# Performance work log

Hardware: AMD Instinct MI355X
Metric: run time of the kernel (lower is better)

Reference implementation:

```python
"""Hybrid decoder layer: one sandwich-normalised mixer sub-layer with three parallel branches
(causal multi-scale pooling mixer, chunked gated DeltaNet, 4-head cross-attention into 256
memory tokens). Each branch is Mamba-style widened with a SiLU gate path, projected to D_MODEL,
merged by per-channel sigmoid gates computed from the normalised input, then one output projection.

Inputs:  x (BATCH, SEQ, D_MODEL), mem (BATCH, MEM_LEN, D_MODEL), per-layer parameters stacked on a
leading DEPTH axis.
Output:  (BATCH, SEQ, D_MODEL).
"""
import math
import jax, jax.numpy as jnp
from jax import lax
import numpy as np

D_MODEL = 1024
BATCH = 8
SEQ = 2048
DEPTH = 1

HEAD_DIM = 128
DN_HEADS = D_MODEL // HEAD_DIM
DN_WIDTH = DN_HEADS * HEAD_DIM
POOL_WINDOWS = (2, 4, 8, 16)
POOL_GROUPS = len(POOL_WINDOWS)
POOL_WIDTH = D_MODEL // 2
POOL_GROUP_DIM = POOL_WIDTH // POOL_GROUPS
MEM_LEN = 256
MEM_HEADS = 4
MEM_WIDTH = D_MODEL // 2
MEM_HEAD_DIM = MEM_WIDTH // MEM_HEADS
CONV_WIDTH = 4
CHUNK = 64
N_BRANCH = 3
EPS = 1e-6

IN_SPLITS = (POOL_WIDTH, POOL_WIDTH, DN_WIDTH, DN_WIDTH, DN_WIDTH, DN_HEADS, DN_HEADS,
             DN_WIDTH, MEM_WIDTH, MEM_WIDTH, N_BRANCH * D_MODEL)
IN_WIDTH = int(sum(IN_SPLITS))
IN_OFFSETS = [int(o) for o in np.cumsum(IN_SPLITS)[:-1]]


def rms_norm(x, w):
    xf = x.astype(jnp.float32)
    y = xf * lax.rsqrt(jnp.mean(xf * xf, axis=-1, keepdims=True) + EPS)
    return (y * w.astype(jnp.float32)).astype(x.dtype)


def l2norm(x):
    return x * lax.rsqrt(jnp.sum(x * x, axis=-1, keepdims=True) + EPS)


def pool_mixer(u, mix_w, scale):
    """Causal multi-scale pooling: per group, trailing-window mean minus token, group linear, scale.
    u (B,S,POOL_WIDTH); mix_w (G,GD,GD); scale (POOL_WIDTH,)."""
    B, S, _ = u.shape
    uf = u.astype(jnp.float32)
    c = jnp.cumsum(uf, axis=1)
    t = jnp.arange(1, S + 1, dtype=jnp.float32)[None, :, None]
    outs = []
    for g, w in enumerate(POOL_WINDOWS):
        sl = slice(g * POOL_GROUP_DIM, (g + 1) * POOL_GROUP_DIM)
        cg = c[..., sl]
        prev = jnp.pad(cg, ((0, 0), (w, 0), (0, 0)))[:, :S]
        mean = (cg - prev) / jnp.minimum(t, float(w))
        outs.append(mean - uf[..., sl])
    p = jnp.stack(outs, axis=2).astype(u.dtype)
    m = jnp.einsum('bsgc,gcd->bsgd', p, mix_w).reshape(B, S, POOL_WIDTH)
    return m * scale


def causal_dwconv(x, w):
    """Depthwise causal conv. x (B,S,C), w (K,C)."""
    K, C = w.shape
    return lax.conv_general_dilated(x, w[:, None, :].astype(x.dtype), window_strides=(1,),
                                    padding=[(K - 1, 0)],
                                    dimension_numbers=('NWC', 'WIO', 'NWC'),
                                    feature_group_count=C)


def gated_delta_rule(q, k, v, g, beta):
    """Chunked gated delta rule: S_t = a_t (I - b_t k_t k_t^T) S_{t-1} + b_t k_t v_t^T, o_t = S_t^T q_t.
    q,k,v (B,S,H,D) f32; g (log decay <= 0), beta (B,S,H) f32. Returns (B,S,H,Dv) f32."""
    B, S, H, Dk = q.shape
    Dv = v.shape[-1]
    N = S // CHUNK

    def chunks(t):
        return t.reshape(B, N, CHUNK, H, -1).transpose(0, 3, 1, 2, 4)

    q = chunks(l2norm(q) * (Dk ** -0.5))
    k = chunks(l2norm(k))
    v = chunks(v)
    g = g.reshape(B, N, CHUNK, H).transpose(0, 3, 1, 2)
    beta = beta.reshape(B, N, CHUNK, H).transpose(0, 3, 1, 2)
    gc = jnp.cumsum(g, axis=-1)

    tril = jnp.tril(jnp.ones((CHUNK, CHUNK), dtype=bool))
    stril = jnp.tril(jnp.ones((CHUNK, CHUNK), dtype=bool), k=-1)
    diff = gc[..., :, None] - gc[..., None, :]
    decay = jnp.where(tril, jnp.exp(jnp.where(tril, diff, 0.0)), 0.0)

    kb = k * beta[..., None]
    A = jnp.where(stril, jnp.einsum('bhnid,bhnjd->bhnij', kb, k) * decay, 0.0)
    eye = jnp.eye(CHUNK, dtype=A.dtype)
    T = lax.linalg.triangular_solve(eye + A, jnp.broadcast_to(eye, A.shape),
                                    left_side=True, lower=True, unit_diagonal=True)
    u = jnp.einsum('bhnij,bhnjd->bhnid', T, v * beta[..., None])
    w = jnp.einsum('bhnij,bhnjd->bhnid', T, kb * jnp.exp(gc)[..., None])
    a_qk = jnp.where(tril, jnp.einsum('bhnid,bhnjd->bhnij', q, k) * decay, 0.0)
    qg = q * jnp.exp(gc)[..., None]
    kd = k * jnp.exp(gc[..., -1:] - gc)[..., None]
    glast = jnp.exp(gc[..., -1])

    xs = tuple(jnp.moveaxis(t, 2, 0) for t in (u, w, a_qk, qg, kd, glast))

    def step(state, inp):
        u_n, w_n, a_n, qg_n, kd_n, gl_n = inp
        v_new = u_n - jnp.einsum('bhck,bhkv->bhcv', w_n, state)
        o = jnp.einsum('bhck,bhkv->bhcv', qg_n, state) + jnp.einsum('bhcj,bhjv->bhcv', a_n, v_new)
        state = state * gl_n[..., None, None] + jnp.einsum('bhck,bhcv->bhkv', kd_n, v_new)
        return state, o

    s0 = jnp.zeros((B, H, Dk, Dv), dtype=jnp.float32)
    _, o = lax.scan(step, s0, xs)
    return o.transpose(1, 0, 3, 2, 4).reshape(B, S, H, Dv)


def memory_attention(qm, mem_n, w_kv):
    """4-head cross-attention from sequence queries into memory tokens. qm (B,S,MEM_WIDTH)."""
    B, S, _ = qm.shape
    kv = mem_n @ w_kv
    km, vm = jnp.split(kv, 2, axis=-1)
    q = qm.reshape(B, S, MEM_HEADS, MEM_HEAD_DIM)
    km = km.reshape(B, -1, MEM_HEADS, MEM_HEAD_DIM)
    vm = vm.reshape(B, -1, MEM_HEADS, MEM_HEAD_DIM)
    s = jnp.einsum('bshd,bmhd->bhsm', q, km).astype(jnp.float32) * (MEM_HEAD_DIM ** -0.5)
    p = jax.nn.softmax(s, axis=-1).astype(vm.dtype)
    return jnp.einsum('bhsm,bmhd->bshd', p, vm).reshape(B, S, MEM_WIDTH)


def hybrid_layer(x, mem, pre_norm_w, mem_norm_w, w_in, conv_w, a_log, dt_bias, dn_norm_w,
                 pool_mix_w, pool_scale, w_mem_kv, w_proj_pool, w_proj_delta, w_proj_mem,
                 w_out, post_norm_w):
    B, S, D = x.shape
    h = rms_norm(x, pre_norm_w)
    proj = h @ w_in
    (xa, za, qd, kd, vd, a_raw, b_raw, zd, qm, zm, gate_raw) = jnp.split(proj, IN_OFFSETS, axis=-1)

    ya = pool_mixer(xa, pool_mix_w, pool_scale) * jax.nn.silu(za)

    qkv = jax.nn.silu(causal_dwconv(jnp.concatenate([qd, kd, vd], axis=-1), conv_w))
    qd, kd, vd = jnp.split(qkv, 3, axis=-1)
    shp = (B, S, DN_HEADS, HEAD_DIM)
    g = -jnp.exp(a_log.astype(jnp.float32)) * jax.nn.softplus(
        a_raw.astype(jnp.float32) + dt_bias.astype(jnp.float32))
    beta = jax.nn.sigmoid(b_raw.astype(jnp.float32))
    o = gated_delta_rule(qd.reshape(shp).astype(jnp.float32), kd.reshape(shp).astype(jnp.float32),
                         vd.reshape(shp).astype(jnp.float32), g, beta)
    yb = rms_norm(o, dn_norm_w).reshape(B, S, DN_WIDTH).astype(x.dtype) * jax.nn.silu(zd)

    yc = memory_attention(qm, rms_norm(mem, mem_norm_w), w_mem_kv) * jax.nn.silu(zm)

    gates = jax.nn.sigmoid(gate_raw).reshape(B, S, N_BRANCH, D)
    y = (gates[:, :, 0] * (ya @ w_proj_pool)
         + gates[:, :, 1] * (yb @ w_proj_delta)
         + gates[:, :, 2] * (yc @ w_proj_mem))
    out = y @ w_out
    return x + rms_norm(out, post_norm_w)


def setup_inputs(seed: int = 0) -> dict:
    key = jax.random.key(seed)
    ks = jax.random.split(key, 20)
    L, D = DEPTH, D_MODEL
    f32 = jnp.float32

    def nrm(k, shape, fan_in):
        return jax.random.normal(k, shape, f32) * (fan_in ** -0.5)

    dt = jnp.exp(jax.random.uniform(ks[8], (L, DN_HEADS), f32, math.log(1e-3), math.log(1e-1)))
    return {
        "x": jax.random.normal(ks[0], (BATCH, SEQ, D), f32),
        "mem": jax.random.normal(ks[1], (BATCH, MEM_LEN, D), f32),
        "pre_norm_w": 1.0 + 0.05 * jax.random.normal(ks[2], (L, D), f32),
        "mem_norm_w": 1.0 + 0.05 * jax.random.normal(ks[3], (L, D), f32),
        "w_in": nrm(ks[4], (L, D, IN_WIDTH), D),
        "conv_w": nrm(ks[5], (L, CONV_WIDTH, 3 * DN_WIDTH), CONV_WIDTH),
        "a_log": jnp.log(jax.random.uniform(ks[6], (L, DN_HEADS), f32, 1.0, 16.0)),
        "dt_bias": dt + jnp.log(-jnp.expm1(-dt)),
        "dn_norm_w": 1.0 + 0.05 * jax.random.normal(ks[7], (L, HEAD_DIM), f32),
        "pool_mix_w": nrm(ks[9], (L, POOL_GROUPS, POOL_GROUP_DIM, POOL_GROUP_DIM), POOL_GROUP_DIM),
        "pool_scale": 1.0 + 0.1 * jax.random.normal(ks[10], (L, POOL_WIDTH), f32),
        "w_mem_kv": nrm(ks[11], (L, D, 2 * MEM_WIDTH), D),
        "w_proj_pool": nrm(ks[12], (L, POOL_WIDTH, D), POOL_WIDTH),
        "w_proj_delta": nrm(ks[13], (L, DN_WIDTH, D), DN_WIDTH),
        "w_proj_mem": nrm(ks[14], (L, MEM_WIDTH, D), MEM_WIDTH),
        "w_out": nrm(ks[15], (L, D, D), D),
        "post_norm_w": 1.0 + 0.05 * jax.random.normal(ks[16], (L, D), f32),
    }


def reference(x, mem, pre_norm_w, mem_norm_w, w_in, conv_w, a_log, dt_bias, dn_norm_w,
              pool_mix_w, pool_scale, w_mem_kv, w_proj_pool, w_proj_delta, w_proj_mem,
              w_out, post_norm_w):
    for l in range(DEPTH):
        x = hybrid_layer(x, mem, pre_norm_w[l], mem_norm_w[l], w_in[l], conv_w[l], a_log[l],
                         dt_bias[l], dn_norm_w[l], pool_mix_w[l], pool_scale[l], w_mem_kv[l],
                         w_proj_pool[l], w_proj_delta[l], w_proj_mem[l], w_out[l], post_norm_w[l])
    return x
```

## Files before the change

### kernel.hip

```cpp
#include <hip/hip_runtime.h>
#include <hip/hip_cooperative_groups.h>
#include <cstdio>
#include <cstdint>
namespace cg = cooperative_groups;

#ifndef MK_PER_PHASE
#define MK_PER_PHASE 0
#endif

#define LAS __attribute__((address_space(3)))
typedef unsigned short bf16_t;
typedef short bf16x8 __attribute__((ext_vector_type(8)));
typedef float f32x4 __attribute__((ext_vector_type(4)));
typedef unsigned u32x4 __attribute__((ext_vector_type(4)));
typedef unsigned u32x2 __attribute__((ext_vector_type(2)));

constexpr int DM = 1024, NB = 8, SEQ = 2048, M = NB * SEQ, INW = 9232, MEML = 256;
constexpr float EPS = 1e-6f;
constexpr size_t MiB = 1u << 20;
constexpr size_t WS_WT = 0;
constexpr size_t WS_WKV = 18 * MiB;
constexpr size_t WS_WP = 20 * MiB;
constexpr size_t WS_WD = 21 * MiB;
constexpr size_t WS_WM = 23 * MiB;
// ... 363 lines not shown
            asm volatile("s_waitcnt vmcnt(0)" ::: "memory");
        }
    }
    __syncthreads();
}


struct Args {
    const float *x, *mem, *pre_w, *mem_w, *w_in, *conv_w, *a_log, *dt_bias, *dn_w, *mix_w, *pool_scale, *w_kv, *w_pp, *w_pd, *w_pm, *w_out, *post_w;
    float* out; unsigned char* ws; int ph_lo, ph_hi;
};

__device__ __forceinline__ float wave_sum(float v) {
    v += __builtin_bit_cast(float, __builtin_amdgcn_update_dpp(0, __builtin_bit_cast(int, v), 0xB1, 0xF, 0xF, false));
    v += __builtin_bit_cast(float, __builtin_amdgcn_update_dpp(0, __builtin_bit_cast(int, v), 0x4E, 0xF, 0xF, false));
    v += __builtin_bit_cast(float, __builtin_amdgcn_update_dpp(0, __builtin_bit_cast(int, v), 0x124, 0xF, 0xF, false));
    v += __builtin_bit_cast(float, __builtin_amdgcn_update_dpp(0, __builtin_bit_cast(int, v), 0x128, 0xF, 0xF, false));
    const int vi = __builtin_bit_cast(int, v);
    const float s0 = __builtin_bit_cast(float, __builtin_amdgcn_readlane(vi, 0)), s1 = __builtin_bit_cast(float, __builtin_amdgcn_readlane(vi, 16));
    const float s2 = __builtin_bit_cast(float, __builtin_amdgcn_readlane(vi, 32)), s3 = __builtin_bit_cast(float, __builtin_amdgcn_readlane(vi, 48));
    return (s0 + s1) + (s2 + s3);
}

__device__ __forceinline__ void p0_transpose_item(const float* W, int ldw, int K, bf16_t* WT, LAS float* scr, int kb, int nb, int lane) {
    const int k0 = 64 * kb, n0 = 32 * nb;
    float tv[32];
#pragma unroll
    for (int i = 0; i < 32; ++i) tv[i] = W[(size_t)(k0 + 2 * i + (lane >> 5)) * ldw + n0 + (lane & 31)];
#pragma unroll
    for (int i = 0; i < 32; ++i) scr[(2 * i + (lane >> 5)) * 33 + (lane & 31)] = tv[i];
    LDS_WAIT();
    const int c = lane & 7;
#pragma unroll
    for (int j = 0; j < 4; ++j) { const int n = (lane >> 3) + 8 * j; const LAS float* s = scr + (8 * c) * 33 + n;
        u32x4 o; o.x = pk2(s[0 * 33], s[1 * 33]); o.y = pk2(s[2 * 33], s[3 * 33]); o.z = pk2(s[4 * 33], s[5 * 33]); o.w = pk2(s[6 * 33], s[7 * 33]);
        *(u32x4*)(WT + (size_t)(n0 + n) * K + k0 + 8 * c) = o; }
    LDS_WAIT();
}

__device__ __forceinline__ void p0_prologue(const Args& a, LAS unsigned char* lds) {
    int tid_ = threadIdx.x; asm volatile("" : "+v"(tid_));
    const int tid = tid_, lane = tid & 63, wave = tid >> 6, G = gridDim.x;
    unsigned char* ws = a.ws;
    LAS float* W16 = (LAS float*)lds;
    LAS float* scr = (LAS float*)(lds + 65536 + wave * 8448);
    for (int idx = tid; idx < 4096; idx += 512) { const int i = idx >> 2, q = idx & 3; const int p = ((i >> 8) * 4 + (i & 3)) * 64 + ((i >> 2) & 63);
        *(LAS f32x4*)(W16 + (q * 1024 + p) * 4) = *(const f32x4*)(a.w_in + (size_t)i * INW + 4096 + 4 * q); }
    for (int i = blockIdx.x * 512 + tid; i < M; i += G * 512) ((float*)(ws + WS_ROWSS))[i] = 0.f;
    for (int i = blockIdx.x * 512 + tid; i < M * 8; i += G * 512) ((float*)(ws + WS_SUMSQ))[i] = 0.f;
    __syncthreads();
    const int gw = blockIdx.x * 8 + wave, NGW = G * 8;
    bf16_t* WT = (bf16_t*)(ws + WS_WT);
#define SEG(src, ldw, Kk, Nseg, dst) { const int ni = ((Kk) / 64) * ((Nseg) / 32); if (r < ni) { const int nblk = (Nseg) / 32; p0_transpose_item((src), (ldw), (Kk), (dst), scr, r / nblk, r % nblk, lane); continue; } r -= ni; }
    constexpr int NITEMS = 16 * 288 + 512 + 256 + 512 + 256 + 512 + 32;
    for (int it = gw; it < NITEMS; it += NGW) {
        int r = it;
        SEG(a.w_in + 0, INW, 1024, 512, WT)
        SEG(a.w_in + 5136, INW, 1024, 512, WT + (size_t)512 * 1024)
        SEG(a.w_in + 1024, INW, 1024, 3072, WT + (size_t)1024 * 1024)
        SEG(a.w_in + 512, INW, 1024, 512, WT + (size_t)4096 * 1024)
        SEG(a.w_in + 4112, INW, 1024, 1024, WT + (size_t)4608 * 1024)
        SEG(a.w_in + 5648, INW, 1024, 512, WT + (size_t)5632 * 1024)
        SEG(a.w_in + 6160, INW, 1024, 3072, WT + (size_t)6144 * 1024)
        SEG(a.w_kv, 1024, 1024, 1024, (bf16_t*)(ws + WS_WKV))
        SEG(a.w_pp, 1024, 512, 1024, (bf16_t*)(ws + WS_WP))
        SEG(a.w_pd, 1024, 1024, 1024, (bf16_t*)(ws + WS_WD))
        SEG(a.w_pm, 1024, 512, 1024, (bf16_t*)(ws + WS_WM))
        SEG(a.w_out, 1024, 1024, 1024, (bf16_t*)(ws + WS_WOUT))
        SEG(a.mix_w + 0 * 16384, 128, 128, 128, (bf16_t*)(ws + WS_WMIX) + 0 * 16384)
        SEG(a.mix_w + 1 * 16384, 128, 128, 128, (bf16_t*)(ws + WS_WMIX) + 1 * 16384)
        SEG(a.mix_w + 2 * 16384, 128, 128, 128, (bf16_t*)(ws + WS_WMIX) + 2 * 16384)
        SEG(a.mix_w + 3 * 16384, 128, 128, 128, (bf16_t*)(ws + WS_WMIX) + 3 * 16384)
    }
#undef SEG
    f32x4 nwx[4], nwm[4];
#pragma unroll
    for (int j = 0; j < 4; ++j) { nwx[j] = ((const f32x4*)a.pre_w)[lane + 64 * j]; nwm[j] = ((const f32x4*)a.mem_w)[lane + 64 * j]; }
    f32x4 vnx[4];
    {   const int m = gw; const float* src = (m >= M) ? a.mem + (size_t)(m - M) * 1024 : a.x + (size_t)m * 1024;
#pragma unroll
        for (int j = 0; j < 4; ++j) vnx[j] = ((const f32x4*)src)[lane + 64 * j]; }
    for (int m = gw; m < M + NB * MEML; m += NGW) {
        const bool is_mem = m >= M;
        bf16_t* dst = is_mem ? (bf16_t*)(ws + WS_MEMN) + (size_t)(m - M) * 1024 : (bf16_t*)(ws + WS_H) + (size_t)m * 1024;
        f32x4 v[4]; float s = 0.f;
#pragma unroll
        for (int j = 0; j < 4; ++j) { v[j] = vnx[j]; s += (v[j].x * v[j].x + v[j].y * v[j].y) + (v[j].z * v[j].z + v[j].w * v[j].w); }
        {   const int m2 = (m + NGW < M + NB * MEML) ? m + NGW : m; const float* src = (m2 >= M) ? a.mem + (size_t)(m2 - M) * 1024 : a.x + (size_t)m2 * 1024;
#pragma unroll
            for (int j = 0; j < 4; ++j) vnx[j] = ((const f32x4*)src)[lane + 64 * j]; }
        const float rstd = 1.0f / sqrtf(wave_sum(s) * (1.f / 1024.f) + EPS);
#pragma unroll
        for (int j = 0; j < 4; ++j) { const f32x4 wv = is_mem ? nwm[j] : nwx[j]; v[j] = v[j] * rstd * wv;
            u32x2 o; o.x = pk2(v[j].x, v[j].y); o.y = pk2(v[j].z, v[j].w); ((u32x2*)dst)[lane + 64 * j] = o; }
        if (!is_mem) {
            f32x4 acc[4];
#pragma unroll
            for (int q = 0; q < 4; ++q) acc[q] = (f32x4){0.f, 0.f, 0.f, 0.f};
#pragma unroll
            for (int j = 0; j < 4; ++j)
#pragma unroll
                for (int e = 0; e < 4; ++e) { const float xv = v[j][e];
#pragma unroll
                    for (int q = 0; q < 4; ++q) { const f32x4 wv = *(const LAS f32x4*)(W16 + (q * 1024 + (j * 4 + e) * 64 + lane) * 4); acc[q] += xv * wv; } }
            float val = 0.f;
#pragma unroll
            for (int q = 0; q < 4; ++q)
#pragma unroll
                for (int e = 0; e < 4; ++e) { const float t = wave_sum(acc[q][e]); if (lane == q * 4 + e) val = t; }
            if (lane < 8) { const float z = val + a.dt_bias[lane]; const float sp = z > 20.f ? z : log1pf(expf(z));
                ((float*)(ws + WS_G))[(size_t)m * 8 + lane] = -expf(a.a_log[lane]) * sp; }
            else if (lane < 16) ((float*)(ws + WS_BETA))[(size_t)m * 8 + lane - 8] = 1.f / (1.f + expf(-val));
        }
    }
}

__device__ __forceinline__ void chunk_load_raw(const Args& a, int item, u32x4 (&raw)[11], int tid) {
    const int n = item & 31, h = (item >> 5) & 7, b = item >> 8; const int r0 = b * SEQ + 64 * n, gci = b * 32 + n;
    const int ten = tid >> 7, cgp = tid & 15, rg = (tid >> 4) & 7;
    if (tid < 384) {
        const bf16_t* src = (const bf16_t*)(a.ws + WS_QKV) + (size_t)ten * M * 1024 + h * 128 + cgp * 8;
#pragma unroll
        for (int i = 0; i < 11; ++i) { const int rr = 8 * rg - 3 + i;
            if (rr >= 0) raw[i] = *(const u32x4*)(src + (size_t)(r0 + rr) * 1024);
            else if (n > 0) raw[i] = *(const u32x4*)((const bf16_t*)(a.ws + WS_HALO) + ((size_t)(gci - 1) * 3 + (rr + 3)) * 3072 + ten * 1024 + h * 128 + cgp * 8);
            else raw[i] = (u32x4){0u, 0u, 0u, 0u}; }
    }
}
__device__ __forceinline__ void chunk_prep_item(const Args& a, LAS unsigned char* lds, int item, u32x4 (&raw)[11], int item_next, float& gpre, float& bpre) {
    int tid_ = threadIdx.x; asm volatile("" : "+v"(tid_));
    const int tid = tid_, lane = tid & 63, wid = tid >> 6, r16 = lane & 15, qp = lane >> 4;
    const int n = item & 31, h = (item >> 5) & 7, b = item >> 8;
    const int r0 = b * SEQ + 64 * n, gci = b * 32 + n;
    unsigned char* ws = a.ws;
    bf16_t* QKV = (bf16_t*)(ws + WS_QKV);
    LAS bf16_t* Kn = (LAS bf16_t*)(lds);
    LAS bf16_t* Qn = (LAS bf16_t*)(lds + 17408);
    LAS bf16_t* VbT = (LAS bf16_t*)(lds + 34816);
    LAS bf16_t* KbgT = (LAS bf16_t*)(lds + 53248);
    LAS bf16_t* Tb = (LAS bf16_t*)(lds + 71680);
    LAS float* Ap = (LAS float*)(lds + 80896);
    LAS float* gcs = (LAS float*)(lds + 98304);
    LAS float* bts = gcs + 64;
    __syncthreads();
    if (wid == 0) {
        float g = gpre;
        const float bt = bpre;
        if (item_next >= 0) { const int n2 = item_next & 31, h2 = (item_next >> 5) & 7, b2 = item_next >> 8; const int r2 = b2 * SEQ + 64 * n2;
            gpre = ((const float*)(ws + WS_G))[(size_t)(r2 + lane) * 8 + h2]; bpre = ((const float*)(ws + WS_BETA))[(size_t)(r2 + lane) * 8 + h2]; }
#pragma unroll
        for (int o = 1; o < 64; o <<= 1) { const float t = __shfl_up(g, o); if (lane >= o) g += t; }
        gcs[lane] = g; bts[lane] = bt;
        if (lane == 63) ((float*)(ws + WS_GL))[item] = __expf(g);
    }
    __syncthreads();
    u32x4 outA[8];
    const int ten = tid >> 7, cgp = tid & 15, rg = (tid >> 4) & 7;
    if (tid < 384) {
        f32x4 cw[4][2];
#pragma unroll
        for (int j = 0; j < 4; ++j) { const float* cp = a.conv_w + (size_t)j * 3072 + ten * 1024 + h * 128 + cgp * 8; cw[j][0] = *(const f32x4*)cp; cw[j][1] = *(const f32x4*)(cp + 4); }
        float y[8][8];
#pragma unroll
        for (int i = 0; i < 8; ++i) {
#pragma unroll
            for (int e = 0; e < 8; ++e) y[i][e] = 0.f;
#pragma unroll
            for (int j = 0; j < 4; ++j) { const u32x4 rv = raw[i + j];
// ... 128 lines not shown
__device__ __forceinline__ bf16x8 ldA_perm(const LAS bf16_t* p) {
    const u32x2 lo = *(const LAS u32x2*)p, hi = *(const LAS u32x2*)(p + 16);
    u32x4 v; v.x = lo.x; v.y = lo.y; v.z = hi.x; v.w = hi.y; return __builtin_bit_cast(bf16x8, v);
}
__device__ __forceinline__ bf16x8 packB(f32x4 t0, f32x4 t1) {
    u32x4 v; v.x = pk2(t0[0], t0[1]); v.y = pk2(t0[2], t0[3]); v.z = pk2(t1[0], t1[1]); v.w = pk2(t1[2], t1[3]); return __builtin_bit_cast(bf16x8, v);
}
constexpr int SC_W = 0, SC_QG = 18432, SC_AQK = 36864, SC_KDT = 47104, SC_BUF = 67584, SC_RED = 2 * SC_BUF, SC_RSTD = SC_RED + 2048;

__device__ __forceinline__ void scan_load(const Args& a, int bh, int n, u32x4 (&stg)[7]) {
    const int tid = threadIdx.x, b = bh >> 3, h = bh & 7; const int r0 = b * SEQ + 64 * n; const int item = bh * 32 + n;
    const bf16_t* QKV = (const bf16_t*)(a.ws + WS_QKV);
    const int c = tid >> 4, k8 = tid & 15;
#pragma unroll
    for (int i = 0; i < 2; ++i) {
        stg[i] = *(const u32x4*)(QKV + (size_t)M * 1024 + (size_t)(r0 + c + 32 * i) * 1024 + h * 128 + k8 * 8);
        stg[2 + i] = *(const u32x4*)(QKV + (size_t)(r0 + c + 32 * i) * 1024 + h * 128 + k8 * 8);
        stg[4 + i] = *(const u32x4*)(QKV + (size_t)2 * M * 1024 + (size_t)(r0 + c + 32 * i) * 1024 + h * 128 + k8 * 8);
    }
    stg[6] = *(const u32x4*)((const bf16_t*)(a.ws + WS_AQK) + (size_t)item * 4096 + tid * 8);
}
__device__ __forceinline__ void st_perm(LAS unsigned char* rowp  , int a4  , u32x4 v) {
    const int p0 = (a4 & 1) * 16 + (a4 >> 1) * 4;
    u32x2 lo; lo.x = v.x; lo.y = v.y; u32x2 hi; hi.x = v.z; hi.y = v.w;
    *(LAS u32x2*)(rowp + p0 * 2) = lo; *(LAS u32x2*)(rowp + (p0 + 8) * 2) = hi;
}
__device__ __forceinline__ void scan_store(LAS unsigned char* buf, const u32x4 (&stg)[7]) {
    const int tid = threadIdx.x; const int c = tid >> 4, k8 = tid & 15;
#pragma unroll
    for (int i = 0; i < 2; ++i) {
        st_perm(buf + SC_W + ((c + 32 * i) * 144 + (k8 >> 2) * 32) * 2, k8 & 3, stg[i]);
        st_perm(buf + SC_QG + ((c + 32 * i) * 144 + (k8 >> 2) * 32) * 2, k8 & 3, stg[2 + i]);
        const int line = c + 32 * i, k = line * 2 + (k8 >> 3), c8 = k8 & 7;
        st_perm(buf + SC_KDT + (k * 80 + (c8 >> 2) * 32) * 2, c8 & 3, stg[4 + i]);
    }
    { const int cc = tid >> 3, j8 = tid & 7; st_perm(buf + SC_AQK + (cc * 80 + (j8 >> 2) * 32) * 2, j8 & 3, stg[6]); }
}
__device__ __forceinline__ float dpp_add16(float v) {
    v += __builtin_bit_cast(float, __builtin_amdgcn_update_dpp(0, __builtin_bit_cast(int, v), 0xB1, 0xF, 0xF, false));
    v += __builtin_bit_cast(float, __builtin_amdgcn_update_dpp(0, __builtin_bit_cast(int, v), 0x4E, 0xF, 0xF, false));
    v += __builtin_bit_cast(float, __builtin_amdgcn_update_dpp(0, __builtin_bit_cast(int, v), 0x124, 0xF, 0xF, false));
    v += __builtin_bit_cast(float, __builtin_amdgcn_update_dpp(0, __builtin_bit_cast(int, v), 0x128, 0xF, 0xF, false));
    return v;
}
#define LDA128(p) (*(const LAS bf16x8*)(p))

struct ScanSet { u32x4 stg[7]; u32x2 u[4]; float gl; };
__device__ __forceinline__ void scan_load_set(const Args& a, int bh, int n, ScanSet& t, int lane, int wid) {
    scan_load(a, bh, n, t.stg);
#pragma unroll
    for (int ct = 0; ct < 4; ++ct) t.u[ct] = ((const u32x2*)(a.ws + WS_U))[(((size_t)(bh * 32 + n) * 8 + wid) * 4 + ct) * 64 + lane];
    t.gl = ((const float*)(a.ws + WS_GL))[bh * 32 + n];
}
__device__ __forceinline__ void scan_step(const Args& a, LAS unsigned char* lds, int bh, int n, f32x4 (&S)[8], ScanSet& T, float dnw, int lane, int wid, int r16, int qp) {
    const int tid = threadIdx.x, b = bh >> 3, h = bh & 7;
    bf16_t* Y = (bf16_t*)a.out;
    LAS unsigned char* buf = lds + (n & 1) * SC_BUF;
    const float gl = T.gl;
    f32x4 vn[4], o[4];
#pragma unroll
    for (int ct = 0; ct < 4; ++ct) { const u32x2 uu = T.u[ct];
        vn[ct] = (f32x4){bflo(uu.x), bfhi(uu.x), bflo(uu.y), bfhi(uu.y)}; o[ct] = (f32x4){0.f, 0.f, 0.f, 0.f}; }
    __builtin_amdgcn_sched_barrier(0);
    if (n + 1 < 32) scan_load_set(a, bh, n + 1, T, lane, wid);
    __builtin_amdgcn_sched_barrier(0);
    bf16x8 sb[4];
#pragma unroll
    for (int s = 0; s < 4; ++s) sb[s] = packB(S[2 * s], S[2 * s + 1]);
    const LAS bf16_t* Wb = (const LAS bf16_t*)(buf + SC_W); const LAS bf16_t* QGb = (const LAS bf16_t*)(buf + SC_QG);
    const LAS bf16_t* AQb = (const LAS bf16_t*)(buf + SC_AQK); const LAS bf16_t* KDb = (const LAS bf16_t*)(buf + SC_KDT);
    bf16x8 fa[8], fb[8];
#define SB() __builtin_amdgcn_sched_barrier(0)
#define LD_VO2(f, ca, cb, sh) do { _Pragma("unroll") for (int s_ = 0; s_ < 2; ++s_) { \
        f[4 * s_ + 0] = LDA128(Wb + (16 * (ca) + r16) * 144 + 32 * ((sh) + s_) + 8 * qp); f[4 * s_ + 1] = LDA128(Wb + (16 * (cb) + r16) * 144 + 32 * ((sh) + s_) + 8 * qp); \
        f[4 * s_ + 2] = LDA128(QGb + (16 * (ca) + r16) * 144 + 32 * ((sh) + s_) + 8 * qp); f[4 * s_ + 3] = LDA128(QGb + (16 * (cb) + r16) * 144 + 32 * ((sh) + s_) + 8 * qp); } } while (0)
#define MM_VO2(f, ca, cb, sh) do { _Pragma("unroll") for (int s_ = 0; s_ < 2; ++s_) { \
        vn[ca] = MFMA16(f[4 * s_ + 0], sb[(sh) + s_], vn[ca]); vn[cb] = MFMA16(f[4 * s_ + 1], sb[(sh) + s_], vn[cb]); \
        o[ca] = MFMA16(f[4 * s_ + 2], sb[(sh) + s_], o[ca]); o[cb] = MFMA16(f[4 * s_ + 3], sb[(sh) + s_], o[cb]); } } while (0)
#define LD_AQ(f) do { _Pragma("unroll") for (int c_ = 0; c_ < 4; ++c_) { f[c_] = LDA128(AQb + (16 * c_ + r16) * 80 + 8 * qp); f[4 + c_] = LDA128(AQb + (16 * c_ + r16) * 80 + 32 + 8 * qp); } } while (0)
#define MM_AQ(f) do { _Pragma("unroll") for (int c_ = 0; c_ < 4; ++c_) o[c_] = MFMA16(f[c_], vb[0], o[c_]); _Pragma("unroll") for (int c_ = 0; c_ < 4; ++c_) o[c_] = MFMA16(f[4 + c_], vb[1], o[c_]); } while (0)
#define LD_KD(f, k0) do { _Pragma("unroll") for (int c_ = 0; c_ < 4; ++c_) { f[c_] = LDA128(KDb + (16 * ((k0) + c_) + r16) * 80 + 8 * qp); f[4 + c_] = LDA128(KDb + (16 * ((k0) + c_) + r16) * 80 + 32 + 8 * qp); } } while (0)
#define MM_KD(f, k0) do { _Pragma("unroll") for (int c_ = 0; c_ < 4; ++c_) S[(k0) + c_] = MFMA16(f[c_], vb[0], S[(k0) + c_] * gl); _Pragma("unroll") for (int c_ = 0; c_ < 4; ++c_) S[(k0) + c_] = MFMA16(f[4 + c_], vb[1], S[(k0) + c_]); } while (0)
    LD_VO2(fa, 0, 1, 0); LD_VO2(fb, 0, 1, 2); SB();
    MM_VO2(fa, 0, 1, 0); SB(); LD_VO2(fa, 2, 3, 0); SB();
    MM_VO2(fb, 0, 1, 2); SB(); LD_VO2(fb, 2, 3, 2); SB();
    MM_VO2(fa, 2, 3, 0); SB(); LD_AQ(fa); SB();
    MM_VO2(fb, 2, 3, 2); SB(); LD_KD(fb, 0); SB();
    bf16x8 vb[2];
#pragma unroll
    for (int s = 0; s < 2; ++s) vb[s] = packB(vn[2 * s], vn[2 * s + 1]);
    MM_AQ(fa); SB(); LD_KD(fa, 4); SB();
    MM_KD(fb, 0); SB();
    MM_KD(fa, 4); SB();
#undef SB
#undef LD_VO2
#undef MM_VO2
#undef LD_AQ
#undef MM_AQ
#undef LD_KD
#undef MM_KD
    {
        float v16[16];
#pragma unroll
        for (int ct = 0; ct < 4; ++ct)
#pragma unroll
            for (int e = 0; e < 4; ++e) v16[4 * ct + e] = o[ct][e] * o[ct][e];
#define DPPF(x, ctrl) __builtin_bit_cast(float, __builtin_amdgcn_update_dpp(0, __builtin_bit_cast(int, (x)), (ctrl), 0xF, 0xF, false))
        float w8[8], w4[4], w2[2];
        const bool b3 = r16 & 8, b2 = r16 & 4, b1 = r16 & 2, b0 = r16 & 1;
#pragma unroll
        for (int j = 0; j < 8; ++j) { const float keep = b3 ? v16[j + 8] : v16[j], send = b3 ? v16[j] : v16[j + 8]; w8[j] = keep + DPPF(send, 0x128); }
#pragma unroll
        for (int j = 0; j < 4; ++j) { const float keep = b2 ? w8[j + 4] : w8[j], send = b2 ? w8[j] : w8[j + 4]; w4[j] = keep + DPPF(send, 0x141); }
#pragma unroll
        for (int j = 0; j < 2; ++j) { const float keep = b1 ? w4[j + 2] : w4[j], send = b1 ? w4[j] : w4[j + 2]; w2[j] = keep + DPPF(send, 0x1B); }
        const float keep = b0 ? w2[1] : w2[0], send = b0 ? w2[0] : w2[1];
        const float tot = keep + DPPF(send, 0xB1);
#undef DPPF
        atomicAdd((float*)(a.ws + WS_SUMSQ) + (size_t)(b * SEQ + 64 * n + 16 * (r16 >> 2) + 4 * qp + (r16 & 3)) * 8 + h, tot);
    }
    if (n + 1 < 32) scan_store(lds + ((n + 1) & 1) * SC_BUF, T.stg);
    const int rowb = b * SEQ + 64 * n;
#pragma unroll
    for (int ct = 0; ct < 4; ++ct)
#pragma unroll
        for (int e = 0; e < 4; ++e) Y[(size_t)(rowb + 16 * ct + 4 * qp + e) * 2048 + 512 + h * 128 + 16 * wid + r16] = (bf16_t)f2bf(o[ct][e] * dnw);
    __syncthreads();
}

__device__ __forceinline__ void scan_bh(const Args& a, LAS unsigned char* lds, int bh) {
    int tid_ = threadIdx.x; asm volatile("" : "+v"(tid_));
    const int tid = tid_, lane = tid & 63, wid = tid >> 6, r16 = lane & 15, qp = lane >> 4;
    const float dnw = a.dn_w[16 * wid + r16];
    f32x4 S[8];
#pragma unroll
    for (int kt = 0; kt < 8; ++kt) S[kt] = (f32x4){0.f, 0.f, 0.f, 0.f};
    ScanSet T;
    __syncthreads();
    scan_load_set(a, bh, 0, T, lane, wid);
    scan_store(lds, T.stg);
    __syncthreads();
#pragma unroll 1
    for (int n = 0; n < 32; ++n) scan_step(a, lds, bh, n, S, T, dnw, lane, wid, r16, qp);
}

__device__ __forceinline__ void attn_item(const Args& a, LAS unsigned char* lds, int item) {
    int tid_ = threadIdx.x; asm volatile("" : "+v"(tid_));
    const int tid = tid_, lane = tid & 63, wid = tid >> 6, r16 = lane & 15, qp = lane >> 4;
    const int qt = item & 15, head = (item >> 4) & 3, b = item >> 6;
    LAS bf16_t* Ks = (LAS bf16_t*)lds;
    LAS bf16_t* Vt = (LAS bf16_t*)(lds + 69632);
    const bf16_t* KM = (const bf16_t*)(a.ws + WS_KMEM); const bf16_t* VM = (const bf16_t*)(a.ws + WS_VMEMT); const bf16_t* QM = (const bf16_t*)(a.ws + WS_QM);
    __syncthreads();
#pragma unroll
    for (int i = 0; i < 8; ++i) { const int p = tid + 512 * i;
        { const int key = p >> 4, d8 = p & 15; *(LAS u32x4*)(Ks + key * 136 + d8 * 8) = *(const u32x4*)(KM + (size_t)(b * 256 + key) * 512 + head * 128 + d8 * 8); }
        { const int d = p >> 5, k8 = p & 31; *(LAS u32x4*)(Vt + d * 264 + k8 * 8) = *(const u32x4*)(VM + (size_t)(head * 128 + d) * 2048 + b * 256 + k8 * 8); } }
    const int qrow = b * SEQ + qt * 128 + 16 * wid + r16;
    bf16x8 qf[4];
#pragma unroll
    for (int s = 0; s < 4; ++s) qf[s] = *(const bf16x8*)(QM + (size_t)qrow * 512 + head * 128 + 32 * s + 8 * qp);
    __syncthreads();
    f32x4 sc[16];
#pragma unroll
    for (int kt = 0; kt < 16; ++kt) { sc[kt] = (f32x4){0.f, 0.f, 0.f, 0.f};
#pragma unroll
        for (int s = 0; s < 4; ++s) sc[kt] = MFMA16(*(const LAS bf16x8*)(Ks + (16 * kt + r16) * 136 + 32 * s + 8 * qp), qf[s], sc[kt]); }
    float mx = -3.0e38f;
#pragma unroll
    for (int kt = 0; kt < 16; ++kt) mx = fmaxf(fmaxf(fmaxf(sc[kt][0], sc[kt][1]), fmaxf(sc[kt][2], sc[kt][3])), mx);
    mx = fmaxf(mx, __shfl_xor(mx, 16)); mx = fmaxf(mx, __shfl_xor(mx, 32));
    const float scl = 0.08838834764831845f; float sum = 0.f;
#pragma unroll
    for (int kt = 0; kt < 16; ++kt)
#pragma unroll
        for (int e = 0; e < 4; ++e) { const float p = __expf((sc[kt][e] - mx) * scl); sc[kt][e] = p; sum += p; }
    sum += __shfl_xor(sum, 16); sum += __shfl_xor(sum, 32);
    f32x4 o[8];
#pragma unroll
    for (int dt = 0; dt < 8; ++dt) o[dt] = (f32x4){0.f, 0.f, 0.f, 0.f};
#pragma unroll
    for (int s = 0; s < 8; ++s) { const bf16x8 pb = packB(sc[2 * s], sc[2 * s + 1]);
#pragma unroll
        for (int dt = 0; dt < 8; ++dt) o[dt] = MFMA16(ldA_perm(Vt + (16 * dt + r16) * 264 + 32 * s + 4 * qp), pb, o[dt]); }
    const float inv = 1.f / sum;
    bf16_t* Y = (bf16_t*)a.out;
#pragma unroll
    for (int dt = 0; dt < 8; ++dt) { u32x2 w; w.x = pk2(o[dt][0] * inv, o[dt][1] * inv); w.y = pk2(o[dt][2] * inv, o[dt][3] * inv);
        *(u32x2*)(Y + (size_t)qrow * 2048 + 1536 + head * 128 + 16 * dt + 4 * qp) = w; }
}

__device__ __forceinline__ void pool_item(const Args& a, LAS unsigned char* lds, int item) {
    int tid_ = threadIdx.x; asm volatile("" : "+v"(tid_));
    const int tid = tid_, lane = tid & 63, wid = tid >> 6, r16 = lane & 15, qp = lane >> 4;
    const int g = item & 3, tt = (item >> 2) & 31, b = item >> 7;
    LAS bf16_t* Xs = (LAS bf16_t*)lds;
// ... 13 lines not shown
        for (int i = 0; i < 16; ++i) { const int row = 16 * rgp + i; const float xv = bflo((unsigned)Xs[(16 + row) * 128 + c]); sum += xv;
            const int t = t0 + row; const float mean = (t + 1 >= w) ? sum * invw : sum / (float)(t + 1);
            Ps[row * 136 + c] = (bf16_t)f2bf(mean - xv);
            sum -= bflo((unsigned)Xs[(16 + row - (w - 1)) * 128 + c]); }
    }
    __syncthreads();
    const bf16_t* WX = (const bf16_t*)(a.ws + WS_WMIX) + g * 16384;
    f32x4 acc[4];
#pragma unroll
    for (int t4 = 0; t4 < 4; ++t4) acc[t4] = (f32x4){0.f, 0.f, 0.f, 0.f};
#pragma unroll
    for (int s = 0; s < 4; ++s) { const bf16x8 af = *(const bf16x8*)(WX + (16 * wid + r16) * 128 + 32 * s + 8 * qp);
#pragma unroll
        for (int t4 = 0; t4 < 4; ++t4) acc[t4] = MFMA16(af, *(const LAS bf16x8*)(Ps + (16 * t4 + r16) * 136 + 32 * s + 8 * qp), acc[t4]); }
    const f32x4 psc = *(const f32x4*)(a.pool_scale + g * 128 + 16 * wid + 4 * qp);
    bf16_t* Y = (bf16_t*)a.out;
#pragma unroll
    for (int t4 = 0; t4 < 4; ++t4) { u32x2 w2; w2.x = pk2(acc[t4][0] * psc[0], acc[t4][1] * psc[1]); w2.y = pk2(acc[t4][2] * psc[2], acc[t4][3] * psc[3]);
        *(u32x2*)(Y + (size_t)(b * SEQ + t0 + 16 * t4 + r16) * 2048 + g * 128 + 16 * wid + 4 * qp) = w2; }
}

#ifndef REP_P0
#define REP_P0 1
#endif
#ifndef REP_P1
#define REP_P1 1
#endif
#ifndef REP_P3
#define REP_P3 1
#endif
#ifndef REP_P5
#define REP_P5 1
#endif
#define P0_BODY if (IN(0)) p0_prologue(a, lds);
#define P1_BODY \
    if (IN(1)) { \
        {   pg8::Gemm g{(const bf16_t*)(ws + WS_H), (const bf16_t*)(ws + WS_WT), 1024, 1024, 1024}; pg8::StaticOrder S; S.init(M, 4096, G, bx); \
            pg8::EpiStage1 E{(bf16_t*)(ws + WS_XA), (bf16_t*)(ws + WS_QM), (bf16_t*)(ws + WS_QKV), (bf16_t*)(ws + WS_HALO)}; \
            pg8::gemm_phase(lds, g, S, E); } \
    }
#ifndef REP_SCAN
#define REP_SCAN 1
#endif
#ifndef REP_ATTN
#define REP_ATTN 1
#endif
#ifndef REP_POOL
#define REP_POOL 1
#endif
#define P3_BODY \
    if (IN(3)) { \
        unsigned* kvcnt = (unsigned*)(ws + WS_CTL) + 8192; \
        if (G >= 128) { \
            if (bx < 64) { for (int rep = 0; rep < REP_SCAN; ++rep) scan_bh(a, lds, bx); } \
            else { const int c = bx - 64, GG = G - 64; \
                if (c < 32) { \
                    pg8::OneUnit S1; \
                    if (c < 16) { S1.u.pm = c >> 1; S1.u.pn = c & 1; pg8::Gemm g{(const bf16_t*)(ws + WS_MEMN), (const bf16_t*)(ws + WS_WKV), 1024, 1024, 1024}; pg8::EpiPlain E{(bf16_t*)(ws + WS_KMEM), 512}; pg8::gemm_phase(lds, g, S1, E); } \
                    else { S1.u.pm = (c - 16) >> 3; S1.u.pn = (c - 16) & 7; pg8::Gemm g{(const bf16_t*)(ws + WS_WKV) + (size_t)512 * 1024, (const bf16_t*)(ws + WS_MEMN), 1024, 1024, 1024}; pg8::EpiPlain E{(bf16_t*)(ws + WS_VMEMT), 2048}; pg8::gemm_phase(lds, g, S1, E); } \
                    asm volatile("s_waitcnt vmcnt(0)" ::: "memory"); __syncthreads(); \
                    if (tid == 0) { __builtin_amdgcn_fence(__ATOMIC_RELEASE, "agent"); asm volatile("s_waitcnt vmcnt(0)" ::: "memory"); __hip_atomic_fetch_add(kvcnt, 1u, __ATOMIC_RELAXED, __HIP_MEMORY_SCOPE_AGENT); } \
                } \
                bool kv_ok = false; \
                for (int it = c; it < 1024 * REP_POOL + 512 * REP_ATTN; it += GG) { \
                    if (it < 1024 * REP_POOL) pool_item(a, lds, it & 1023); \
                    else { \
                        if (!kv_ok) { if (tid == 0) { unsigned sp = 0; while (__hip_atomic_load(kvcnt, __ATOMIC_RELAXED, __HIP_MEMORY_SCOPE_AGENT) < 32u) { __builtin_amdgcn_s_sleep(2); if (++sp > (1u << 20)) break; } \
                                __builtin_amdgcn_fence(__ATOMIC_ACQUIRE, "agent"); asm volatile("s_waitcnt vmcnt(0)" ::: "memory"); } __syncthreads(); kv_ok = true; } \
                        attn_item(a, lds, (it - 1024 * REP_POOL) & 511); } } } \
        } else { \
            for (int it = bx; it < 32; it += G) { pg8::OneUnit S1; \
                    if (it < 16) { S1.u.pm = it >> 1; S1.u.pn = it & 1; pg8::Gemm g{(const bf16_t*)(ws + WS_MEMN), (const bf16_t*)(ws + WS_WKV), 1024, 1024, 1024}; pg8::EpiPlain E{(bf16_t*)(ws + WS_KMEM), 512}; pg8::gemm_phase(lds, g, S1, E); } \
                    else { S1.u.pm = (it - 16) >> 3; S1.u.pn = (it - 16) & 7; pg8::Gemm g{(const bf16_t*)(ws + WS_WKV) + (size_t)512 * 1024, (const bf16_t*)(ws + WS_MEMN), 1024, 1024, 1024}; pg8::EpiPlain E{(bf16_t*)(ws + WS_VMEMT), 2048}; pg8::gemm_phase(lds, g, S1, E); } } \
            xcd_barrier(xbar); \
            for (int it = bx; it < 64 + 512 + 1024; it += G) { if (it < 64) scan_bh(a, lds, it); else if (it < 576) attn_item(a, lds, it - 64); else pool_item(a, lds, it - 576); } \
        } \
    }
#define P5_BODY \
    if (IN(5)) { \
        pg8::StaticOrder SO; SO.init(M, 1024, G, bx); \
        pg8::OneUnit S1; \
        if (SO.next(0, S1.u)) { \
            bf16_t* Y = (bf16_t*)(ws + WS_Y); const bf16_t* YC = (const bf16_t*)a.out; const bf16_t* GT = (const bf16_t*)(ws + WS_GATE); \
            {   pg8::Gemm g{YC, (const bf16_t*)(ws + WS_WP), 2048, 512, 512}; pg8::EpiProj<0> E{GT, Y}; pg8::gemm_phase(lds, g, S1, E); } \
            {   pg8::Gemm g{YC + 512, (const bf16_t*)(ws + WS_WD), 2048, 1024, 1024}; pg8::EpiProj<1> E{GT, Y}; pg8::gemm_phase(lds, g, S1, E); } \
            {   pg8::Gemm g{YC + 1536, (const bf16_t*)(ws + WS_WM), 2048, 512, 512}; pg8::EpiProj<2> E{GT, Y}; pg8::gemm_phase(lds, g, S1, E); } \
        } \
    }
__global__ void __launch_bounds__(512, 2) hybrid_fwd(Args a) {
    extern __shared__ __attribute__((aligned(16))) unsigned char lds_raw[];
    LAS unsigned char* lds = (LAS unsigned char*)lds_raw;
    const int G = gridDim.x, bx = blockIdx.x, tid = threadIdx.x;
    unsigned char* ws = a.ws;
    const int lo = a.ph_lo, hi = a.ph_hi;
    volatile LAS unsigned* xst = (volatile LAS unsigned*)(lds + LDS_BYTES - 16);
    if (tid < 4) xst[tid] = 0u;
    __syncthreads();
    XcdBarrier xbar; xbar.bar = (unsigned*)(ws + WS_CTL); xbar.x = 0; xbar.st = xst;
    if (hi - lo > 1) xbar = xcd_barrier_post((unsigned*)(ws + WS_CTL), xst);
    if (lo == 0x7fffffff) cg::this_grid().sync();
#define IN(k) (lo <= (k) && (k) < hi)
#define SEAM(k) do { if (IN(k) && IN((k) + 1)) xcd_barrier(xbar); } while (0)
    P0_BODY
#if REP_P0 > 1
    xcd_barrier(xbar);
    P0_BODY
#endif
    SEAM(0);
    P1_BODY
#if REP_P1 > 1
    xcd_barrier(xbar);
    P1_BODY
#endif
    SEAM(1);
#ifndef NO_P2
    if (IN(2)) { u32x4 raw[11]; float gpre = 0.f, bpre = 0.f; if (bx < 2048) { chunk_load_raw(a, bx, raw, tid); if (tid < 64) { const int n2 = bx & 31, h2 = (bx >> 5) & 7, b2 = bx >> 8; const int r2 = b2 * SEQ + 64 * n2; gpre = ((const float*)(ws + WS_G))[(size_t)(r2 + tid) * 8 + h2]; bpre = ((const float*)(ws + WS_BETA))[(size_t)(r2 + tid) * 8 + h2]; } }
        for (int it = bx; it < 2048; it += G) chunk_prep_item(a, lds, it, raw, (it + G < 2048) ? it + G : -1, gpre, bpre); }
#endif
    SEAM(2);
    P3_BODY
#if REP_P3 > 1
    xcd_barrier(xbar);
    P3_BODY
#endif
    SEAM(3);
    if (IN(4)) {
        {   pg8::Gemm g{(const bf16_t*)(ws + WS_H), (const bf16_t*)(ws + WS_WT) + (size_t)4096 * 1024, 1024, 1024, 1024}; pg8::StaticOrder S; S.init(M, 2048, G, bx);
            pg8::EpiZ E{(bf16_t*)a.out, (const float*)(ws + WS_SUMSQ)}; pg8::gemm_phase(lds, g, S, E); }
        {   pg8::Gemm g{(const bf16_t*)(ws + WS_H), (const bf16_t*)(ws + WS_WT) + (size_t)6144 * 1024, 1024, 1024, 1024}; pg8::StaticOrder S; S.init(M, 3072, G, bx);
            pg8::EpiGate E{(bf16_t*)(ws + WS_GATE)}; pg8::gemm_phase(lds, g, S, E); }
    }
    SEAM(4);
    P5_BODY
#if REP_P5 > 1
    xcd_barrier(xbar);
    P5_BODY
#endif
    SEAM(5);
    if (IN(6)) {
        pg8::Gemm g{(const bf16_t*)(ws + WS_Y), (const bf16_t*)(ws + WS_WOUT), 1024, 1024, 1024}; pg8::StaticOrder S; S.init(M, 1024, G, bx);
        pg8::EpiOutNorm E{a.out, a.x, a.post_w, (float*)(ws + WS_ROWSS), (unsigned*)(ws + WS_CTL) + 4096};
        pg8::gemm_phase(lds, g, S, E);
    }
#undef IN
#undef SEAM
}

extern "C" void kernel_launch(void* const* d_in, const int* in_sizes, int n_in, void* d_out, int out_size, void* d_ws, size_t ws_size, hipStream_t stream) {
    static int grid = 0;
    if (grid == 0) {
        if (n_in != 17 || out_size != M * DM || ws_size < WS_END) { fprintf(stderr, "kernel_launch: unexpected shapes (n_in %d out %d ws %zu)\n", n_in, out_size, ws_size); grid = -1; return; }
        int dev = 0, cus = 0, per_cu = 0;
        hipGetDevice(&dev); hipDeviceGetAttribute(&cus, hipDeviceAttributeMultiprocessorCount, dev);
        if (hipFuncSetAttribute((const void*)hybrid_fwd, hipFuncAttributeMaxDynamicSharedMemorySize, LDS_BYTES) != hipSuccess) { fprintf(stderr, "kernel_launch: hipFuncSetAttribute failed\n"); grid = -1; return; }
        if (hipOccupancyMaxActiveBlocksPerMultiprocessor(&per_cu, (const void*)hybrid_fwd, 512, LDS_BYTES) != hipSuccess || per_cu < 1) { fprintf(stderr, "kernel_launch: occupancy query gives %d\n", per_cu); per_cu = 1; }
        (void)hipGetLastError();
        grid = cus * 1;
        if (grid > 256) grid = 256;
    }
    if (grid < 0) return;
    Args a{};
    a.x = (const float*)d_in[0]; a.mem = (const float*)d_in[1]; a.pre_w = (const float*)d_in[2]; a.mem_w = (const float*)d_in[3]; a.w_in = (const float*)d_in[4];
    a.conv_w = (const float*)d_in[5]; a.a_log = (const float*)d_in[6]; a.dt_bias = (const float*)d_in[7]; a.dn_w = (const float*)d_in[8]; a.mix_w = (const float*)d_in[9];
    a.pool_scale = (const float*)d_in[10]; a.w_kv = (const float*)d_in[11]; a.w_pp = (const float*)d_in[12]; a.w_pd = (const float*)d_in[13]; a.w_pm = (const float*)d_in[14];
    a.w_out = (const float*)d_in[15]; a.post_w = (const float*)d_in[16];
    a.out = (float*)d_out; a.ws = (unsigned char*)d_ws;
#if MK_PER_PHASE
    for (int p = 0; p < 7; ++p) { a.ph_lo = p; a.ph_hi = p + 1; hipLaunchKernelGGL(hybrid_fwd, dim3(grid), dim3(512), LDS_BYTES, stream, a); }
#else
    a.ph_lo = 0; a.ph_hi = 7;
    if (hipMemsetAsync((char*)d_ws + WS_CTL, 0, 65536, stream) != hipSuccess) { fprintf(stderr, "kernel_launch: memset of the barrier words failed\n"); return; }
// ... 6 lines not shown
```

Measured before the change: 767.1 us.

## Defer late-phase weight transposes into phase 3 to overlap with scan

Transposes of weights that are only needed in phases 4 and 5 (the gate and z projections, branch projections, output projection) are moved out of the phase-0 prologue. The attention and pool blocks now run them at the end of phase 3, while the 64 scan blocks are still doing their serial DeltaNet recurrence. This shortens the critical-path prologue and fills otherwise idle time during the scan. It also adds a scan accum flag and a REP_P12 repetition loop for benchmarking. The cost is extra LDS reuse and work on the non-scan blocks, which could delay phase 3 if those blocks are themselves on the critical path.

```diff
diff --git a/kernel.hip b/kernel.hip
--- a/kernel.hip
+++ b/kernel.hip
@@ -439,27 +439,18 @@
     const int gw = blockIdx.x * 8 + wave, NGW = G * 8;
     bf16_t* WT = (bf16_t*)(ws + WS_WT);
 #define SEG(src, ldw, Kk, Nseg, dst) { const int ni = ((Kk) / 64) * ((Nseg) / 32); if (r < ni) { const int nblk = (Nseg) / 32; p0_transpose_item((src), (ldw), (Kk), (dst), scr, r / nblk, r % nblk, lane); continue; } r -= ni; }
-    constexpr int NITEMS = 16 * 288 + 512 + 256 + 512 + 256 + 512 + 32;
+    constexpr int NITEMS = 16 * 128 + 512 + 32;
     for (int it = gw; it < NITEMS; it += NGW) {
         int r = it;
         SEG(a.w_in + 0, INW, 1024, 512, WT)
         SEG(a.w_in + 5136, INW, 1024, 512, WT + (size_t)512 * 1024)
         SEG(a.w_in + 1024, INW, 1024, 3072, WT + (size_t)1024 * 1024)
-        SEG(a.w_in + 512, INW, 1024, 512, WT + (size_t)4096 * 1024)
-        SEG(a.w_in + 4112, INW, 1024, 1024, WT + (size_t)4608 * 1024)
-        SEG(a.w_in + 5648, INW, 1024, 512, WT + (size_t)5632 * 1024)
-        SEG(a.w_in + 6160, INW, 1024, 3072, WT + (size_t)6144 * 1024)
         SEG(a.w_kv, 1024, 1024, 1024, (bf16_t*)(ws + WS_WKV))
-        SEG(a.w_pp, 1024, 512, 1024, (bf16_t*)(ws + WS_WP))
-        SEG(a.w_pd, 1024, 1024, 1024, (bf16_t*)(ws + WS_WD))
-        SEG(a.w_pm, 1024, 512, 1024, (bf16_t*)(ws + WS_WM))
-        SEG(a.w_out, 1024, 1024, 1024, (bf16_t*)(ws + WS_WOUT))
         SEG(a.mix_w + 0 * 16384, 128, 128, 128, (bf16_t*)(ws + WS_WMIX) + 0 * 16384)
         SEG(a.mix_w + 1 * 16384, 128, 128, 128, (bf16_t*)(ws + WS_WMIX) + 1 * 16384)
         SEG(a.mix_w + 2 * 16384, 128, 128, 128, (bf16_t*)(ws + WS_WMIX) + 2 * 16384)
         SEG(a.mix_w + 3 * 16384, 128, 128, 128, (bf16_t*)(ws + WS_WMIX) + 3 * 16384)
     }
-#undef SEG
     f32x4 nwx[4], nwm[4];
 #pragma unroll
     for (int j = 0; j < 4; ++j) { nwx[j] = ((const f32x4*)a.pre_w)[lane + 64 * j]; nwm[j] = ((const f32x4*)a.mem_w)[lane + 64 * j]; }
@@ -501,6 +492,29 @@
         }
     }
 }
+
+__device__ __forceinline__ void late_transposes(const Args& a, LAS unsigned char* lds, int c, int GG) {
+    int tid_ = threadIdx.x; asm volatile("" : "+v"(tid_));
+    const int tid = tid_, lane = tid & 63, wave = tid >> 6;
+    unsigned char* ws = a.ws; bf16_t* WT = (bf16_t*)(ws + WS_WT);
+    LAS float* scr = (LAS float*)(lds + wave * 8448);
+    __syncthreads();
+    const int gw = c * 8 + wave, NGW = GG * 8;
+    constexpr int NITEMS = 16 * 160 + 256 + 512 + 256 + 512;
+    for (int it = gw; it < NITEMS; it += NGW) {
+        int r = it;
+        SEG(a.w_in + 512, INW, 1024, 512, WT + (size_t)4096 * 1024)
+        SEG(a.w_in + 4112, INW, 1024, 1024, WT + (size_t)4608 * 1024)
+        SEG(a.w_in + 5648, INW, 1024, 512, WT + (size_t)5632 * 1024)
+        SEG(a.w_in + 6160, INW, 1024, 3072, WT + (size_t)6144 * 1024)
+        SEG(a.w_pp, 1024, 512, 1024, (bf16_t*)(ws + WS_WP))
+        SEG(a.w_pd, 1024, 1024, 1024, (bf16_t*)(ws + WS_WD))
+        SEG(a.w_pm, 1024, 512, 1024, (bf16_t*)(ws + WS_WM))
+        SEG(a.w_out, 1024, 1024, 1024, (bf16_t*)(ws + WS_WOUT))
+    }
+    __syncthreads();
+}
+#undef SEG
 
 __device__ __forceinline__ void chunk_load_raw(const Args& a, int item, u32x4 (&raw)[11], int tid) {
     const int n = item & 31, h = (item >> 5) & 7, b = item >> 8; const int r0 = b * SEQ + 64 * n, gci = b * 32 + n;
@@ -735,7 +749,7 @@
     for (int ct = 0; ct < 4; ++ct) t.u[ct] = ((const u32x2*)(a.ws + WS_U))[(((size_t)(bh * 32 + n) * 8 + wid) * 4 + ct) * 64 + lane];
     t.gl = ((const float*)(a.ws + WS_GL))[bh * 32 + n];
 }
-__device__ __forceinline__ void scan_step(const Args& a, LAS unsigned char* lds, int bh, int n, f32x4 (&S)[8], ScanSet& T, float dnw, int lane, int wid, int r16, int qp) {
+__device__ __forceinline__ void scan_step(const Args& a, LAS unsigned char* lds, int bh, int n, f32x4 (&S)[8], ScanSet& T, float dnw, int lane, int wid, int r16, int qp, bool accum) {
     const int tid = threadIdx.x, b = bh >> 3, h = bh & 7;
     bf16_t* Y = (bf16_t*)a.out;
     LAS unsigned char* buf = lds + (n & 1) * SC_BUF;
@@ -800,7 +814,7 @@
         const float keep = b0 ? w2[1] : w2[0], send = b0 ? w2[0] : w2[1];
         const float tot = keep + DPPF(send, 0xB1);
 #undef DPPF
-        atomicAdd((float*)(a.ws + WS_SUMSQ) + (size_t)(b * SEQ + 64 * n + 16 * (r16 >> 2) + 4 * qp + (r16 & 3)) * 8 + h, tot);
+        if (accum) atomicAdd((float*)(a.ws + WS_SUMSQ) + (size_t)(b * SEQ + 64 * n + 16 * (r16 >> 2) + 4 * qp + (r16 & 3)) * 8 + h, tot);
     }
     if (n + 1 < 32) scan_store(lds + ((n + 1) & 1) * SC_BUF, T.stg);
     const int rowb = b * SEQ + 64 * n;
@@ -811,7 +825,7 @@
     __syncthreads();
 }
 
-__device__ __forceinline__ void scan_bh(const Args& a, LAS unsigned char* lds, int bh) {
+__device__ __forceinline__ void scan_bh(const Args& a, LAS unsigned char* lds, int bh, bool accum = true) {
     int tid_ = threadIdx.x; asm volatile("" : "+v"(tid_));
     const int tid = tid_, lane = tid & 63, wid = tid >> 6, r16 = lane & 15, qp = lane >> 4;
     const float dnw = a.dn_w[16 * wid + r16];
@@ -824,7 +838,7 @@
     scan_store(lds, T.stg);
     __syncthreads();
 #pragma unroll 1
-    for (int n = 0; n < 32; ++n) scan_step(a, lds, bh, n, S, T, dnw, lane, wid, r16, qp);
+    for (int n = 0; n < 32; ++n) scan_step(a, lds, bh, n, S, T, dnw, lane, wid, r16, qp, accum);
 }
 
 __device__ __forceinline__ void attn_item(const Args& a, LAS unsigned char* lds, int item) {
@@ -944,7 +958,7 @@
     if (IN(3)) { \
         unsigned* kvcnt = (unsigned*)(ws + WS_CTL) + 8192; \
         if (G >= 128) { \
-            if (bx < 64) { for (int rep = 0; rep < REP_SCAN; ++rep) scan_bh(a, lds, bx); } \
+            if (bx < 64) { for (int rep = 0; rep < REP_SCAN; ++rep) scan_bh(a, lds, bx, rep == 0); } \
             else { const int c = bx - 64, GG = G - 64; \
                 if (c < 32) { \
                     pg8::OneUnit S1; \
@@ -959,13 +973,15 @@
                     else { \
                         if (!kv_ok) { if (tid == 0) { unsigned sp = 0; while (__hip_atomic_load(kvcnt, __ATOMIC_RELAXED, __HIP_MEMORY_SCOPE_AGENT) < 32u) { __builtin_amdgcn_s_sleep(2); if (++sp > (1u << 20)) break; } \
                                 __builtin_amdgcn_fence(__ATOMIC_ACQUIRE, "agent"); asm volatile("s_waitcnt vmcnt(0)" ::: "memory"); } __syncthreads(); kv_ok = true; } \
-                        attn_item(a, lds, (it - 1024 * REP_POOL) & 511); } } } \
+                        attn_item(a, lds, (it - 1024 * REP_POOL) & 511); } } \
+                late_transposes(a, lds, c, GG); } \
         } else { \
             for (int it = bx; it < 32; it += G) { pg8::OneUnit S1; \
                     if (it < 16) { S1.u.pm = it >> 1; S1.u.pn = it & 1; pg8::Gemm g{(const bf16_t*)(ws + WS_MEMN), (const bf16_t*)(ws + WS_WKV), 1024, 1024, 1024}; pg8::EpiPlain E{(bf16_t*)(ws + WS_KMEM), 512}; pg8::gemm_phase(lds, g, S1, E); } \
                     else { S1.u.pm = (it - 16) >> 3; S1.u.pn = (it - 16) & 7; pg8::Gemm g{(const bf16_t*)(ws + WS_WKV) + (size_t)512 * 1024, (const bf16_t*)(ws + WS_MEMN), 1024, 1024, 1024}; pg8::EpiPlain E{(bf16_t*)(ws + WS_VMEMT), 2048}; pg8::gemm_phase(lds, g, S1, E); } } \
             xcd_barrier(xbar); \
             for (int it = bx; it < 64 + 512 + 1024; it += G) { if (it < 64) scan_bh(a, lds, it); else if (it < 576) attn_item(a, lds, it - 64); else pool_item(a, lds, it - 576); } \
+            late_transposes(a, lds, bx, G); \
         } \
     }
 #define P5_BODY \
@@ -999,6 +1015,11 @@
     P0_BODY
 #endif
     SEAM(0);
+#ifndef REP_P12
+#define REP_P12 1
+#endif
+    for (int rep12 = 0; rep12 < REP_P12; ++rep12) {
+    if (rep12) xcd_barrier(xbar);
     P1_BODY
 #if REP_P1 > 1
     xcd_barrier(xbar);
@@ -1009,6 +1030,7 @@
     if (IN(2)) { u32x4 raw[11]; float gpre = 0.f, bpre = 0.f; if (bx < 2048) { chunk_load_raw(a, bx, raw, tid); if (tid < 64) { const int n2 = bx & 31, h2 = (bx >> 5) & 7, b2 = bx >> 8; const int r2 = b2 * SEQ + 64 * n2; gpre = ((const float*)(ws + WS_G))[(size_t)(r2 + tid) * 8 + h2]; bpre = ((const float*)(ws + WS_BETA))[(size_t)(r2 + tid) * 8 + h2]; } }
         for (int it = bx; it < 2048; it += G) chunk_prep_item(a, lds, it, raw, (it + G < 2048) ? it + G : -1, gpre, bpre); }
 #endif
+    }
     SEAM(2);
     P3_BODY
 #if REP_P3 > 1
```

After: 761.3 us. Within noise of the previous version (-0.8%).
